# Optimization experiments

Measured on AMD Instinct MI355X. Metric: run time of the kernel, lower is better.

## Reference

```python
import math
import jax, jax.numpy as jnp
from jax import lax

D_MODEL = 1024
BATCH = 8
SEQ = 4096
DEPTH = 1

GRID_W = 64
CTX_LEN = 256
N_MOD = 9
FFN_DIM = 2816
RMS_EPS = 1e-6
S5_WIDTH = 512
S5_GROUP = 16
S5_GROUPS = S5_WIDTH // S5_GROUP
S5_STATE = 64
RWKV_WIDTH = 512
RWKV_HEAD = 64
RWKV_HEADS = RWKV_WIDTH // RWKV_HEAD
DECAY_LORA = 64
AAA_LORA = 64
GATE_LORA = 128
LN_X_EPS = 64e-5
CONV_K = 3
IN_COLS = S5_WIDTH + 3 * RWKV_WIDTH + 2 * DECAY_LORA + 2 * AAA_LORA + GATE_LORA + 2 * D_MODEL


def rmsnorm(x, g):
    xf = x.astype(jnp.float32)
    y = xf * lax.rsqrt(jnp.mean(xf * xf, axis=-1, keepdims=True) + RMS_EPS)
    return (y * g.astype(jnp.float32)).astype(x.dtype)


def modulate(x, g, shift, scale):
    return rmsnorm(x, g) * (1.0 + scale) + shift


def half_ffn(x, mod, j, g, w_gate, w_up, w_down):
    h = modulate(x, g, mod[3 * j], mod[3 * j + 1])
    y = (jax.nn.silu(h @ w_gate) * (h @ w_up)) @ w_down
    return x + 0.5 * mod[3 * j + 2] * y


def centred_conv(x, w, rows):
    b, n, ch = x.shape
    img = x.reshape(b, rows, n // rows, ch)
    out = lax.conv_general_dilated(img, w[:, :, None, :].astype(x.dtype), window_strides=(1, 1), padding='SAME',
                                   dimension_numbers=('NHWC', 'HWIO', 'NHWC'), feature_group_count=ch)
    return out.reshape(b, n, ch)


def _cmul(ar, ai, br, bi):
    return ar * br - ai * bi, ar * bi + ai * br


def _s5_combine(e1, e2):
    a1r, a1i, b1r, b1i = e1
    a2r, a2i, b2r, b2i = e2
    ar, ai = _cmul(a2r, a2i, a1r, a1i)
    br, bi = _cmul(a2r, a2i, b1r, b1i)
    return ar, ai, br + b2r, bi + b2i


def s5_scan(u, lam_re, lam_im, log_dt, b_re, b_im, c_re, c_im, h0_re, h0_im, reverse):
    f32 = jnp.float32
    lam_re = lam_re.astype(f32)
    lam_im = lam_im.astype(f32)
    dt = jnp.exp(log_dt.astype(f32))[:, None]
    mag = jnp.exp(dt * lam_re)
    ab_re = mag * jnp.cos(dt * lam_im)
    ab_im = mag * jnp.sin(dt * lam_im)
    den = lam_re * lam_re + lam_im * lam_im
    z_re = ((ab_re - 1.0) * lam_re + ab_im * lam_im) / den
    z_im = (ab_im * lam_re - (ab_re - 1.0) * lam_im) / den
    bb_re, bb_im = _cmul(z_re[..., None], z_im[..., None], b_re.astype(f32), b_im.astype(f32))
    if reverse:
        u = u[:, ::-1]
    xr = jnp.einsum('blgi,gpi->lbgp', u, bb_re)
    xi = jnp.einsum('blgi,gpi->lbgp', u, bb_im)
    hr, hi = _cmul(ab_re, ab_im, h0_re, h0_im)
    xr = xr.at[0].add(hr)
    xi = xi.at[0].add(hi)
    n = u.shape[1]
    a_re = jnp.broadcast_to(ab_re, (n, 1) + ab_re.shape)
    a_im = jnp.broadcast_to(ab_im, (n, 1) + ab_im.shape)
    _, _, s_re, s_im = lax.associative_scan(_s5_combine, (a_re, a_im, xr, xi), axis=0)
    y = jnp.einsum('lbgp,gip->blgi', s_re, c_re.astype(f32)) - jnp.einsum('lbgp,gip->blgi', s_im, c_im.astype(f32))
    if reverse:
        y = y[:, ::-1]
    return y, s_re[-1], s_im[-1]


def rwkv_step(S, inp):
    r, w, k, v, aa, bb = inp
    sa = jnp.einsum('bhij,bhj->bhi', S, aa)
    S = S * w[:, :, None, :] + sa[..., None] * bb[:, :, None, :] + v[..., None] * k[:, :, None, :]
    return S, jnp.einsum('bhij,bhj->bhi', S, r)


def rwkv_scan(r, w, k, v, aa, bb, S0, reverse):
    xs = (r.transpose(1, 0, 2, 3), w.transpose(1, 0, 2, 3), k.transpose(1, 0, 2, 3),
          v.transpose(1, 0, 2, 3), aa.transpose(1, 0, 2, 3), bb.transpose(1, 0, 2, 3))
    S, ys = lax.scan(rwkv_step, S0, xs, reverse=reverse)
    return ys.transpose(1, 0, 2, 3), S


def zero_states(b):
    zs = jnp.zeros((b, S5_GROUPS, S5_STATE), jnp.float32)
    zr = jnp.zeros((b, RWKV_HEADS, RWKV_HEAD, RWKV_HEAD), jnp.float32)
    return (zs, zs, zs, zs, zr, zr)


def token_mixers(h, rows, init, p, need_out):
    b, n, _ = h.shape
    f32 = jnp.float32
    proj = h @ p['w_in']
    o1 = S5_WIDTH
    o2 = o1 + 3 * RWKV_WIDTH
    o3 = o2 + 2 * DECAY_LORA
    o4 = o3 + 2 * AAA_LORA
    o5 = o4 + GATE_LORA
    o6 = o5 + D_MODEL
    u = proj[..., :o1].astype(f32)
    rkv = proj[..., o1:o2]
    wd = proj[..., o2:o3].astype(f32).reshape(b, n, 2, DECAY_LORA)
    ad = proj[..., o3:o4].astype(f32).reshape(b, n, 2, AAA_LORA)
    gd = proj[..., o4:o5].astype(f32)
    gate_a = proj[..., o5:o6]
    gate_b = proj[..., o6:]

    ug = u.reshape(b, n, S5_GROUPS, S5_GROUP)
    ya_f, sf_re, sf_im = s5_scan(ug, p['s5_A_re'][0], p['s5_A_im'][0], p['s5_log_dt'][0], p['s5_B_re'][0],
                                 p['s5_B_im'][0], p['s5_C_re'][0], p['s5_C_im'][0], init[0], init[1], False)
    ya_b, sb_re, sb_im = s5_scan(ug, p['s5_A_re'][1], p['s5_A_im'][1], p['s5_log_dt'][1], p['s5_B_re'][1],
                                 p['s5_B_im'][1], p['s5_C_re'][1], p['s5_C_im'][1], init[2], init[3], True)

    rkv = centred_conv(rkv, p['rwkv_conv'], rows).astype(f32)
    r, k, v = jnp.split(rkv, 3, axis=-1)
    w_log = p['rwkv_w0'] + jnp.einsum('bldr,drc->bldc', jnp.tanh(wd), p['rwkv_w2'])
    decay = jnp.exp(-jnp.exp(-jax.nn.softplus(-w_log) - 0.5))
    iclr = jax.nn.sigmoid(p['rwkv_a0'] + jnp.einsum('bldr,drc->bldc', ad, p['rwkv_a2']))
    g = jax.nn.sigmoid(gd) @ p['rwkv_g2']

    def heads(t):
        return t.reshape(t.shape[:-1] + (RWKV_HEADS, RWKV_HEAD))

    kk = heads(k * p['rwkv_k_k'])
    kk = kk * lax.rsqrt(jnp.sum(kk * kk, axis=-1, keepdims=True) + 1e-12)
    k_t = heads(k[:, :, None] * (1.0 + (iclr - 1.0) * p['rwkv_k_a']))
    a_h = heads(iclr)
    d_h = heads(decay)
    rh = heads(r)
    vh = heads(v)
    yb_f, S_f = rwkv_scan(rh, d_h[:, :, 0], k_t[:, :, 0], vh, -kk, kk * a_h[:, :, 0], init[4], False)
    yb_b, S_b = rwkv_scan(rh, d_h[:, :, 1], k_t[:, :, 1], vh, -kk, kk * a_h[:, :, 1], init[5], True)
    states = (sf_re, sf_im, sb_re, sb_im, S_f, S_b)
    if not need_out:
        return None, states

    ya = (ya_f + ya_b).reshape(b, n, S5_WIDTH) + p['s5_D'] * u
    ya = jax.nn.gelu(ya)
    ya = ya * jax.nn.sigmoid(ya @ p['s5_w_glu'])

    yb = yb_f + yb_b
    mu = jnp.mean(yb, axis=-1, keepdims=True)
    var = jnp.mean(jnp.square(yb - mu), axis=-1, keepdims=True)
    yb = ((yb - mu) * lax.rsqrt(var + LN_X_EPS)).reshape(b, n, RWKV_WIDTH) * p['rwkv_ln_g'] + p['rwkv_ln_b']
    bonus = jnp.sum(jnp.sum(rh[:, :, None] * k_t * p['rwkv_r_k'], axis=-1, keepdims=True), axis=2) * vh
    yb = yb + bonus.reshape(b, n, RWKV_WIDTH)
    yb = (yb * g) @ p['rwkv_w_o']

    merged = jax.nn.sigmoid(gate_a) * (ya @ p['s5_w_proj']) + jax.nn.sigmoid(gate_b) * yb
    return merged.astype(h.dtype) @ p['w_out'], states


def setup_inputs(seed: int = 0) -> dict:
    key = jax.random.key(seed)
    ks = iter(jax.random.split(key, 48))

    def nrm(shape, scale):
        return scale * jax.random.normal(next(ks), shape, jnp.float32)

    D = D_MODEL
    G, P, GS = S5_GROUPS, S5_STATE, S5_GROUP
    W = RWKV_WIDTH
    x = nrm((BATCH, SEQ, D), 1.0)
    c = nrm((BATCH, D), 1.0)
    ctx = nrm((BATCH, CTX_LEN, D), 1.0)
    c_ctx = nrm((D,), 1.0)
    w_mod = nrm((DEPTH, D, N_MOD * D), 0.5 * D ** -0.5)
    b_mod = nrm((DEPTH, N_MOD * D), 0.01)
    norm_g = 1.0 + nrm((DEPTH, 3, D), 0.02)
    ffn_w_gate = nrm((DEPTH, 2, D, FFN_DIM), D ** -0.5)
    ffn_w_up = nrm((DEPTH, 2, D, FFN_DIM), D ** -0.5)
    ffn_w_down = nrm((DEPTH, 2, FFN_DIM, D), FFN_DIM ** -0.5)
    w_in = nrm((DEPTH, D, IN_COLS), D ** -0.5)
    n_idx = jnp.arange(P, dtype=jnp.float32)
    s5_A_re = -0.5 + nrm((DEPTH, 2, G, P), 0.01)
    s5_A_im = math.pi * n_idx + nrm((DEPTH, 2, G, P), 0.01)
    s5_log_dt = jax.random.uniform(next(ks), (DEPTH, 2, G), jnp.float32, math.log(1e-3), math.log(1e-1))
    s5_B_re = nrm((DEPTH, 2, G, P, GS), (2.0 * GS) ** -0.5)
    s5_B_im = nrm((DEPTH, 2, G, P, GS), (2.0 * GS) ** -0.5)
    s5_C_re = nrm((DEPTH, 2, G, GS, P), P ** -0.5)
    s5_C_im = nrm((DEPTH, 2, G, GS, P), P ** -0.5)
    s5_D = nrm((DEPTH, S5_WIDTH), 1.0)
    s5_w_glu = nrm((DEPTH, S5_WIDTH, S5_WIDTH), S5_WIDTH ** -0.5)
    s5_w_proj = nrm((DEPTH, S5_WIDTH, D), S5_WIDTH ** -0.5)
    rwkv_conv = nrm((DEPTH, CONV_K, CONV_K, 3 * W), 0.1).at[:, 1, 1].add(1.0)
    ramp = jnp.linspace(0.0, 1.0, W, dtype=jnp.float32)
    rwkv_w0 = -6.0 + 7.0 * ramp ** 0.8 + nrm((DEPTH, 2, W), 0.1)
    rwkv_w2 = nrm((DEPTH, 2, DECAY_LORA, W), 0.1 * DECAY_LORA ** -0.5)
    rwkv_a0 = nrm((DEPTH, 2, W), 0.1)
    rwkv_a2 = nrm((DEPTH, 2, AAA_LORA, W), AAA_LORA ** -0.5)
    rwkv_g2 = nrm((DEPTH, GATE_LORA, W), GATE_LORA ** -0.5)
    rwkv_k_k = 0.85 + nrm((DEPTH, W), 0.02)
    rwkv_k_a = 1.0 + nrm((DEPTH, W), 0.02)
    rwkv_r_k = nrm((DEPTH, RWKV_HEADS, RWKV_HEAD), 0.1)
    rwkv_ln_g = 1.0 + nrm((DEPTH, W), 0.02)
    rwkv_ln_b = nrm((DEPTH, W), 0.01)
    rwkv_w_o = nrm((DEPTH, W, D), W ** -0.5)
    w_out = nrm((DEPTH, D, D), D ** -0.5)
    final_g = 1.0 + nrm((D,), 0.02)
# ... rest of the reference not shown
```

## Files before the change

### kernel.hip

```cpp
#include <hip/hip_runtime.h>
#include <hip/hip_cooperative_groups.h>
#include <cstdio>
#include <cstdint>
namespace cg = cooperative_groups;

namespace pg8 {
#define PG8_LAS __attribute__((address_space(3)))
typedef unsigned short bf16_t;
typedef short bf16x8 __attribute__((ext_vector_type(8)));
typedef float f32x4 __attribute__((ext_vector_type(4)));
typedef unsigned u32x4 __attribute__((ext_vector_type(4)));
typedef unsigned u32x2 __attribute__((ext_vector_type(2)));
constexpr int BM = 256, BK = 64, HALF = 128, HTB = HALF * BK * 2, STAGE_BYTES = 8 * HTB, NXCD = 8, WGM = 8;

__host__ __device__ __forceinline__ int lds_byte(int r, int c) { const int st = (r >> 4) * 2 + (c >> 5), rr = r & 15, cc = c & 31, ob = rr * 64 + cc * 2; return st * 1024 + (ob ^ (((ob >> 9) & 1) << 5)); }
__host__ __device__ __forceinline__ void stage_rc(int b, int& R, int& C) { const int st = b / 1024, sb = b % 1024, swz = sb ^ (((sb >> 9) & 1) << 5); R = (st >> 1) * 16 + swz / 64; C = (st & 1) * 32 + (swz % 64) / 2; }
__host__ __device__ __forceinline__ int perm32(int rho) { const int n = rho >> 4, i = rho & 15; return 8 * (i >> 2) + 4 * n + (i & 3); }

struct Unit { int pm, pn; };
struct Gemm { const bf16_t* A; const bf16_t* Bt; int M, N, K; };

struct StaticOrder {
    int nM, nN, nwg, G, c;
    __host__ __device__ void init(int M, int N, int G_, int c_) { nM = M / BM; nN = N / BM; nwg = nM * nN; G = G_; c = c_; }
// ... 224 lines not shown
        if (sum == G) break;
        __builtin_amdgcn_s_sleep(1);
        if ((++sp & 255u) == 0u) { if (xb_ld(&bar[XB_TMO])) break; if (sp > XB_SPIN_CAP) { atomicAdd(&bar[XB_TMO], 1u); break; } }
    }
    nloc = mine > 0u ? mine : 1u; nx = cnt > 0u ? cnt : 1u;
}
__device__ __forceinline__ void xcd_barrier(const XcdBarrier& b) {
    asm volatile("s_waitcnt vmcnt(0)" ::: "memory");
    __syncthreads();
    if (threadIdx.x == 0) {
        unsigned* bar = b.bar;
        __builtin_amdgcn_s_waitcnt(0);
        unsigned nloc = b.st[0], nx = b.st[1];
        if (nloc == 0u) { xcd_barrier_complete(bar, b.x, nloc, nx); b.st[0] = nloc; b.st[1] = nx; }
        const unsigned old = xb_add(&bar[XB_XSUB(b.x)], 1u);
        const unsigned gen = old / nloc;
        if (old + 1u == (gen + 1u) * nloc) {
            __builtin_amdgcn_fence(__ATOMIC_RELEASE, "agent");
            asm volatile("s_waitcnt vmcnt(0)" ::: "memory");
            const unsigned og = xb_add(&bar[XB_TOP], 1u);
            const unsigned tg = og / nx;
            if (og + 1u == (tg + 1u) * nx) xb_add(&bar[XB_TOPGEN], 1u);
            else XB_SPIN(xb_ld(&bar[XB_TOPGEN]) == tg, bar);
            __builtin_amdgcn_fence(__ATOMIC_ACQUIRE, "agent");
            xb_add(&bar[XB_XGEN(b.x)], 1u);
            asm volatile("s_waitcnt vmcnt(0)" ::: "memory");
        } else {
            XB_SPIN(xb_ld(&bar[XB_XGEN(b.x)]) == gen, bar);
            __builtin_amdgcn_fence(__ATOMIC_ACQUIRE, "agent");
            asm volatile("s_waitcnt vmcnt(0)" ::: "memory");
        }
    }
    __syncthreads();
}

struct EpiGU {
    static constexpr bool PERM = true;
    bf16_t* O;
    __device__ __forceinline__ void operator()(f32x4 (&acc)[2][2][4][2], const Unit& u, int wr, int wc, int fr, int fq) const {
        asm volatile("" : "+v"(fr), "+v"(fq));
        const int row0 = u.pm * 256 + wr * 64 + fr, col0 = (u.pn * 256 + wc * 32 + 8 * fq) >> 1;
#pragma unroll
        for (int ai = 0; ai < 2; ++ai)
#pragma unroll
            for (int m = 0; m < 4; ++m) { bf16_t* rowp = O + (size_t)(row0 + ai * 128 + m * 16) * FF + col0;
#pragma unroll
                for (int bj = 0; bj < 2; ++bj) { const f32x4 g = acc[ai][bj][m][0], up = acc[ai][bj][m][1];
                    u32x2 w; w.x = pk2(siluf_(g[0]) * up[0], siluf_(g[1]) * up[1]); w.y = pk2(siluf_(g[2]) * up[2], siluf_(g[3]) * up[3]);
                    *(u32x2*)(rowp + bj * 64) = w; } }
    }
};
struct EpiRes {
    static constexpr bool PERM = false;
    const float* srcx; float* dstx; const float* srcc; float* dstc; const float* mod; float scale;
    __device__ __forceinline__ void operator()(f32x4 (&acc)[2][2][4][2], const Unit& u, int wr, int wc, int fr, int fq) const {
        asm volatile("" : "+v"(fr), "+v"(fq));
        const int rowt = u.pm * 256; const bool isx = rowt < TX;
        const int bi = isx ? (rowt >> 12) : 8;
        const float* src = isx ? srcx : srcc - (size_t)TX * D; float* dst = isx ? dstx : dstc - (size_t)TX * D;
        const int row0 = rowt + wr * 64 + fr, col0 = u.pn * 256 + wc * 32 + 4 * fq;
#pragma unroll
        for (int bj = 0; bj < 2; ++bj)
#pragma unroll
            for (int n = 0; n < 2; ++n) { const f32x4 mv = *(const f32x4*)(mod + (size_t)bi * NMODC + col0 + bj * 128 + n * 16) * scale;
#pragma unroll
                for (int ai = 0; ai < 2; ++ai)
#pragma unroll
                    for (int m = 0; m < 4; ++m) acc[ai][bj][m][n] *= mv; }
        f32x4 cur[4], nxt[4];
#pragma unroll
        for (int q = 0; q < 4; ++q) cur[q] = *(const f32x4*)(src + (size_t)row0 * D + col0 + (q >> 1) * 128 + (q & 1) * 16);
#pragma unroll
        for (int g = 0; g < 8; ++g) {
            const int ai = g >> 2, m = g & 3;
            if (g < 7) { const size_t rn = (size_t)(row0 + ((g + 1) >> 2) * 128 + ((g + 1) & 3) * 16) * D + col0;
#pragma unroll
                for (int q = 0; q < 4; ++q) nxt[q] = *(const f32x4*)(src + rn + (q >> 1) * 128 + (q & 1) * 16); }
            const size_t ro = (size_t)(row0 + ai * 128 + m * 16) * D + col0;
#pragma unroll
            for (int q = 0; q < 4; ++q) *(f32x4*)(dst + ro + (q >> 1) * 128 + (q & 1) * 16) = cur[q] + acc[ai][q >> 1][m][q & 1];
#pragma unroll
            for (int q = 0; q < 4; ++q) cur[q] = nxt[q];
        }
    }
};
struct EpiIn {
    static constexpr bool PERM = true;
    bf16_t *U, *RKVP, *LA;
    __device__ __forceinline__ void operator()(f32x4 (&acc)[2][2][4][2], const Unit& u, int wr, int wc, int fr, int fq) const {
        asm volatile("" : "+v"(fr), "+v"(fq));
        const int row0 = u.pm * 256 + wr * 64 + fr;
#pragma unroll
        for (int bj = 0; bj < 2; ++bj) {
            const int c0 = u.pn * 256 + bj * 128 + wc * 32 + 8 * fq;
            if (c0 >= 2432) continue;
            bf16_t* base; int ld, cc, act = 0;
            if (c0 < 512) { base = U; ld = 512; cc = c0; }
            else if (c0 < 2048) { base = RKVP; ld = 1536; cc = c0 - 512; }
            else { base = LA; ld = 384; cc = c0 - 2048; act = (cc < 128) ? 1 : (cc < 256 ? 0 : 2); }
#pragma unroll
            for (int ai = 0; ai < 2; ++ai)
#pragma unroll
                for (int m = 0; m < 4; ++m) {
                    float v[8];
#pragma unroll
                    for (int j = 0; j < 4; ++j) { v[j] = acc[ai][bj][m][0][j]; v[4 + j] = acc[ai][bj][m][1][j]; }
                    if (act == 1) {
#pragma unroll
                        for (int j = 0; j < 8; ++j) v[j] = tanhf_(v[j]);
                    } else if (act == 2) {
// ... 43 lines not shown
template <int MODE> struct EpiBf {
    static constexpr bool PERM = true;
    bf16_t* O; int ld; const bf16_t* aux; int ldaux;
    __device__ __forceinline__ void operator()(f32x4 (&acc)[2][2][4][2], const Unit& u, int wr, int wc, int fr, int fq) const {
        asm volatile("" : "+v"(fr), "+v"(fq));
        const int row0 = u.pm * 256 + wr * 64 + fr, col0 = u.pn * 256 + wc * 32 + 8 * fq;
        const int auxc = (MODE == 3) ? 1024 + col0 : col0;
        u32x4 ca[2], co[2], na[2], no[2];
        if (MODE >= 1) {
#pragma unroll
            for (int bj = 0; bj < 2; ++bj) { ca[bj] = *(const u32x4*)(aux + (size_t)row0 * ldaux + auxc + bj * 128);
                if (MODE == 3) co[bj] = *(const u32x4*)(O + (size_t)row0 * ld + col0 + bj * 128); }
        }
#pragma unroll
        for (int g = 0; g < 8; ++g) {
            const int ai = g >> 2, m = g & 3;
            const size_t row = (size_t)(row0 + ai * 128 + m * 16);
            if (MODE >= 1 && g < 7) { const size_t rn = (size_t)(row0 + ((g + 1) >> 2) * 128 + ((g + 1) & 3) * 16);
#pragma unroll
                for (int bj = 0; bj < 2; ++bj) { na[bj] = *(const u32x4*)(aux + rn * ldaux + auxc + bj * 128);
                    if (MODE == 3) no[bj] = *(const u32x4*)(O + rn * ld + col0 + bj * 128); } }
#pragma unroll
            for (int bj = 0; bj < 2; ++bj) {
                float v[8];
#pragma unroll
                for (int j = 0; j < 4; ++j) { v[j] = acc[ai][bj][m][0][j]; v[4 + j] = acc[ai][bj][m][1][j]; }
                if (MODE == 0) {
#pragma unroll
                    for (int j = 0; j < 8; ++j) v[j] = sigmoidf_(v[j]);
                } else if (MODE == 1) {
                    float a[8]; unpack8(ca[bj], a);
#pragma unroll
                    for (int j = 0; j < 8; ++j) v[j] = a[j] * sigmoidf_(v[j]);
                } else if (MODE == 2) {
                    float a[8]; unpack8(ca[bj], a);
#pragma unroll
                    for (int j = 0; j < 8; ++j) v[j] = a[j] * v[j];
                } else {
                    float a[8], o[8]; unpack8(ca[bj], a); unpack8(co[bj], o);
#pragma unroll
                    for (int j = 0; j < 8; ++j) v[j] = o[j] + a[j] * v[j];
                }
                *(u32x4*)(O + row * ld + col0 + bj * 128) = pack8(v);
            }
            if (MODE >= 1) {
#pragma unroll
                for (int bj = 0; bj < 2; ++bj) { ca[bj] = na[bj]; if (MODE == 3) co[bj] = no[bj]; }
            }
        }
    }
};

template <class Epi>
__device__ __forceinline__ void run_gemm(unsigned char* smem, const bf16_t* A, const bf16_t* Bt, int M, int N, int K, const Epi& E) {
    pg8::Gemm g; g.A = A; g.Bt = Bt; g.M = M; g.N = N; g.K = K;
    pg8::StaticOrder S; S.init(M, N, gridDim.x, bid_l());
    pg8::gemm_phase<Epi, pg8::StaticOrder>((PG8_LAS unsigned char*)smem, g, S, E);
}

__device__ __forceinline__ void tconv_job(unsigned char* smem, const float* src, int K, int ldsrc, int c0, int ncols, bf16_t* dst, int mode, int& base) {
    float* tile = (float*)smem;
    const int G = gridDim.x, bid = bid_l(), tid = tid_l();
    const int ntn = ncols / 64, ntk = K / 64, ntiles = ntn * ntk;
    int t = (bid - (base % G) + G) % G;
    for (; t < ntiles; t += G) {
        const int tk = t / ntn, tn = t % ntn, k0 = tk * 64, n0 = tn * 64;
        {
            const int r = tid >> 4, c4 = tid & 15;
#pragma unroll
            for (int i = 0; i < 2; ++i) {
                const f32x4 v = *(const f32x4*)(src + (size_t)(k0 + r + 32 * i) * ldsrc + c0 + n0 + 4 * c4);
                float* tp = tile + (r + 32 * i) * 65 + 4 * c4; tp[0] = v[0]; tp[1] = v[1]; tp[2] = v[2]; tp[3] = v[3];
            }
        }
        __syncthreads();
        {
            const int n = tid >> 3, k8 = tid & 7;
            float v[8];
#pragma unroll
            for (int j = 0; j < 8; ++j) v[j] = tile[(8 * k8 + j) * 65 + n];
            const int ng = n0 + n;
            const int row = (mode == 0) ? ng : ((ng >> 2) * 8 + (ng & 3) + (mode == 2 ? 4 : 0));
            *(u32x4*)(dst + (size_t)row * K + k0 + 8 * k8) = pack8(v);
        }
        __syncthreads();
    }
    base += ntiles;
}

__device__ __forceinline__ void phase0(KP kp_, unsigned char* smem) {
    KP_LAUNDER(kp, kp_);
    unsigned char* ws = kp->ws;
    const int G = gridDim.x, bid = bid_l(), tid = tid_l();
    const int gtid = bid * NTHR + tid, gthreads = G * NTHR;
    int base = 0;
    for (int l = 0; l < 2; ++l) {
        bf16_t* wgu = (bf16_t*)(ws + (l == 0 ? OFF_WGU1 : OFF_WGU2));
        tconv_job(smem, kp->w_gate + (size_t)l * D * FF, D, FF, 0, FF, wgu, 1, base);
        tconv_job(smem, kp->w_up + (size_t)l * D * FF, D, FF, 0, FF, wgu, 2, base);
        tconv_job(smem, kp->w_down + (size_t)l * FF * D, FF, D, 0, D, (bf16_t*)(ws + (l == 0 ? OFF_WD1 : OFF_WD2)), 0, base);
    }
    tconv_job(smem, kp->w_in, D, INC, 0, 2432, (bf16_t*)(ws + OFF_WIN1), 0, base);
    tconv_job(smem, kp->w_in, D, INC, 2432, 2048, (bf16_t*)(ws + OFF_WGATE), 0, base);
    tconv_job(smem, kp->s5_w_glu, 512, 512, 0, 512, (bf16_t*)(ws + OFF_WGLU), 0, base);
    tconv_job(smem, kp->s5_w_proj, 512, D, 0, D, (bf16_t*)(ws + OFF_WPROJ), 0, base);
    tconv_job(smem, kp->rwkv_w_o, 512, D, 0, D, (bf16_t*)(ws + OFF_WO), 0, base);
    tconv_job(smem, kp->w_out, D, D, 0, D, (bf16_t*)(ws + OFF_WOUT), 0, base);
    { unsigned* z = (unsigned*)(ws + OFF_WIN1 + (size_t)2432 * D * 2); for (int i = gtid; i < 128 * D / 2; i += gthreads) z[i] = 0u; }
    { bf16_t* wl = (bf16_t*)(ws + OFF_WLORA);
      for (int i = gtid; i < 2560 * 384; i += gthreads) {
          const int n = i / 384, k = i - n * 384, seg = n >> 9, c = n & 511; float v = 0.f;
          if (seg == 0) { if (k < 64) v = kp->rwkv_w2[(size_t)(0 * 64 + k) * 512 + c]; }
          else if (seg == 1) { if (k >= 64 && k < 128) v = kp->rwkv_w2[(size_t)(1 * 64 + k - 64) * 512 + c]; }
          else if (seg == 2) { if (k >= 128 && k < 192) v = kp->rwkv_a2[(size_t)(0 * 64 + k - 128) * 512 + c]; }
          else if (seg == 3) { if (k >= 192 && k < 256) v = kp->rwkv_a2[(size_t)(1 * 64 + k - 192) * 512 + c]; }
          else { if (k >= 256) v = kp->rwkv_g2[(size_t)(k - 256) * 512 + c]; }
          wl[i] = (bf16_t)f2bf(v);
      } }
    { float* abar = (float*)(ws + OFF_S5A); bf16_t* bb = (bf16_t*)(ws + OFF_S5B); bf16_t* cc = (bf16_t*)(ws + OFF_S5C);
      for (int i = gtid; i < 2 * 32 * 64; i += gthreads) {
          const int dg = i >> 6, pp = i & 63;
          const float lre = kp->s5_A_re[i], lim = kp->s5_A_im[i], dt = expf(kp->s5_log_dt[dg]);
          const float mag = expf(dt * lre), abr = mag * cosf(dt * lim), abi = mag * sinf(dt * lim);
          const float den = lre * lre + lim * lim;
          const float zr = ((abr - 1.0f) * lre + abi * lim) / den, zi = (abi * lre - (abr - 1.0f) * lim) / den;
          abar[2 * i] = abr; abar[2 * i + 1] = abi;
          for (int k = 0; k < 16; ++k) {
              const float br = kp->s5_B_re[(size_t)i * 16 + k], bi = kp->s5_B_im[(size_t)i * 16 + k];
              bb[((size_t)dg * 128 + pp) * 16 + k] = (bf16_t)f2bf(zr * br - zi * bi);
              bb[((size_t)dg * 128 + 64 + pp) * 16 + k] = (bf16_t)f2bf(zr * bi + zi * br);
              cc[((size_t)dg * 16 + k) * 128 + 2 * pp] = (bf16_t)f2bf(kp->s5_C_re[((size_t)dg * 16 + k) * 64 + pp]);
              cc[((size_t)dg * 16 + k) * 128 + 2 * pp + 1] = (bf16_t)f2bf(-kp->s5_C_im[((size_t)dg * 16 + k) * 64 + pp]);
          }
      } }
    { float* sc = (float*)smem;
      float* red = sc + 9 * 1024;
      float* MOD = (float*)(ws + OFF_MOD);
      __syncthreads();
      for (int i = tid; i < 9 * 1024; i += NTHR) { const float v = (i < 8 * 1024) ? kp->c[i] : kp->c_ctx[i - 8 * 1024]; sc[i] = siluf_(v); }
      __syncthreads();
      const int kg = tid >> 5, col = tid & 31;
      for (int slab = bid; slab < NMODC / 32; slab += G) {
          const int n0 = slab * 32;
          float a[9];
#pragma unroll
          for (int r = 0; r < 9; ++r) a[r] = 0.f;
          for (int k = kg; k < 1024; k += 16) {
              const float w = kp->w_mod[(size_t)k * NMODC + n0 + col];
#pragma unroll
              for (int r = 0; r < 9; ++r) a[r] += sc[r * 1024 + k] * w;
          }
#pragma unroll
          for (int r = 0; r < 9; ++r) red[(kg * 9 + r) * 32 + col] = a[r];
          __syncthreads();
          if (tid < 288) { const int r = tid >> 5, cl = tid & 31; float s = kp->b_mod[n0 + cl];
#pragma unroll
              for (int q = 0; q < 16; ++q) s += red[(q * 9 + r) * 32 + cl];
              MOD[(size_t)r * NMODC + n0 + cl] = s; }
          __syncthreads();
      } }
}

__device__ __forceinline__ void norm_phase(const float* srcx, const float* srcc, int nrows, const float* g, const float* MOD, int shift_idx, bf16_t* dst) {
    const int tidl = tid_l(); const int wave = tidl >> 6, lane = tidl & 63;
    const int gw = bid_l() * 8 + wave, nw = gridDim.x * 8;
    f32x4 gv[4];
#pragma unroll
    for (int i = 0; i < 4; ++i) gv[i] = *(const f32x4*)(g + lane * 4 + 256 * i);
    f32x4 v[4], s0[4], s1[4], nv[4], n0[4], n1[4];
#define NP_LOAD(V, S0, S1, r) do { const float* src_ = ((r) < TX) ? srcx + (size_t)(r) * D : srcc + (size_t)((r) - TX) * D; \
        const int bi_ = ((r) < TX) ? ((r) >> 12) : 8; const float* sh_ = MOD + (size_t)bi_ * NMODC + shift_idx * 1024; \
        _Pragma("unroll") for (int i = 0; i < 4; ++i) { V[i] = *(const f32x4*)(src_ + lane * 4 + 256 * i); S0[i] = *(const f32x4*)(sh_ + lane * 4 + 256 * i); S1[i] = *(const f32x4*)(sh_ + 1024 + lane * 4 + 256 * i); } } while (0)
    if (gw < nrows) NP_LOAD(v, s0, s1, gw);
    for (int r = gw; r < nrows; r += nw) {
        const int rn = r + nw;
        if (rn < nrows) NP_LOAD(nv, n0, n1, rn);
        float ss = 0.f;
#pragma unroll
        for (int i = 0; i < 4; ++i) ss += v[i][0] * v[i][0] + v[i][1] * v[i][1] + v[i][2] * v[i][2] + v[i][3] * v[i][3];
        ss = wave_sum(ss);
        const float rstd = rsqrtf(ss * (1.0f / 1024.0f) + 1e-6f);
#pragma unroll
        for (int i = 0; i < 4; ++i) {
            const f32x4 o = v[i] * rstd * gv[i] * (s1[i] + 1.0f) + s0[i];
            u32x2 w; w.x = pk2(o[0], o[1]); w.y = pk2(o[2], o[3]);
            *(u32x2*)(dst + (size_t)r * D + lane * 4 + 256 * i) = w;
        }
#pragma unroll
        for (int i = 0; i < 4; ++i) { v[i] = nv[i]; s0[i] = n0[i]; s1[i] = n1[i]; }
    }
#undef NP_LOAD
}
__device__ __forceinline__ void final_norm_phase(float* io, const float* g) {
    const int tidl = tid_l(); const int wave = tidl >> 6, lane = tidl & 63;
    const int gw = bid_l() * 8 + wave, nw = gridDim.x * 8;
    f32x4 gv[4];
#pragma unroll
    for (int i = 0; i < 4; ++i) gv[i] = *(const f32x4*)(g + lane * 4 + 256 * i);
    f32x4 v[4], nv[4];
#pragma unroll
    for (int i = 0; i < 4; ++i) v[i] = *(const f32x4*)(io + (size_t)gw * D + lane * 4 + 256 * i);
    for (int r = gw; r < TX; r += nw) {
        const int rn = r + nw;
        if (rn < TX) {
#pragma unroll
            for (int i = 0; i < 4; ++i) nv[i] = *(const f32x4*)(io + (size_t)rn * D + lane * 4 + 256 * i);
        }
        float ss = 0.f;
#pragma unroll
        for (int i = 0; i < 4; ++i) ss += v[i][0] * v[i][0] + v[i][1] * v[i][1] + v[i][2] * v[i][2] + v[i][3] * v[i][3];
        ss = wave_sum(ss);
        const float rstd = rsqrtf(ss * (1.0f / 1024.0f) + 1e-6f);
#pragma unroll
        for (int i = 0; i < 4; ++i) *(f32x4*)(io + (size_t)r * D + lane * 4 + 256 * i) = v[i] * rstd * gv[i];
#pragma unroll
        for (int i = 0; i < 4; ++i) v[i] = nv[i];
    }
}
// ... 12 lines not shown
        _Pragma("unroll") for (int dy = 0; dy < 3; ++dy) _Pragma("unroll") for (int dx = 0; dx < 3; ++dx) { \
            const int yy_ = y_ + dy - 1, xx_ = x_ + dx - 1; const bool ok_ = (yy_ >= 0) && (yy_ < H_) && (xx_ >= 0) && (xx_ < W_); \
            const int row_ = ok_ ? rowbase_ + yy_ * W_ + xx_ : t_; VM |= ok_ ? (1u << (dy * 3 + dx)) : 0u; \
            TP[dy * 3 + dx] = *(const u32x2*)(RKVP + (size_t)row_ * 1536 + ch_); \
            WT[dy * 3 + dx] = *(const f32x4*)(rwkv_conv + (size_t)(dy * 3 + dx) * 1536 + ch_); } } while (0)
    if (gw < TT * 6) CV_LOAD(tp, wt, vm, gw);
    for (int task = gw; task < TT * 6; task += nw) {
        const int tnx = task + nw;
        if (tnx < TT * 6) CV_LOAD(ntp, nwt, nvm, tnx);
        const int t = task / 6, grp = task - t * 6, ch = grp * 256 + lane * 4;
        float a[4] = {0.f, 0.f, 0.f, 0.f};
#pragma unroll
        for (int q = 0; q < 9; ++q) { const float m = ((vm >> q) & 1u) ? 1.0f : 0.0f; const f32x4 cw = wt[q] * m;
            a[0] += bflo(tp[q].x) * cw[0]; a[1] += bfhi(tp[q].x) * cw[1]; a[2] += bflo(tp[q].y) * cw[2]; a[3] += bfhi(tp[q].y) * cw[3]; }
        u32x2 o; o.x = pk2(a[0], a[1]); o.y = pk2(a[2], a[3]);
        *(u32x2*)(RKV + (size_t)t * 1536 + ch) = o;
        if (grp == 2 || grp == 3) {
            const f32x4 kk = *(const f32x4*)(rwkv_k_k + ch - 512);
            const float k0 = bflo(o.x) * kk[0], k1 = bfhi(o.x) * kk[1], k2 = bflo(o.y) * kk[2], k3 = bfhi(o.y) * kk[3];
            float s = k0 * k0 + k1 * k1 + k2 * k2 + k3 * k3;
            s += __shfl_xor(s, 1); s += __shfl_xor(s, 2); s += __shfl_xor(s, 4); s += __shfl_xor(s, 8);
            if ((lane & 15) == 0) KN[(size_t)t * 8 + ((ch - 512) >> 6)] = rsqrtf(s + 1e-12f);
        }
#pragma unroll
        for (int q = 0; q < 9; ++q) { tp[q] = ntp[q]; wt[q] = nwt[q]; }
        vm = nvm;
    }
#undef CV_LOAD
}

__device__ __forceinline__ int scan_row(int dir, int b, int s) {
    if (s < CTXL) { const int n = dir ? (CTXL - 1 - s) : s; return TX + b * CTXL + n; }
    const int s2 = s - CTXL; const int n = dir ? (SEQ - 1 - s2) : s2; return b * SEQ + n;
}
constexpr int NCHUNK = (CTXL + SEQ) / 16;
constexpr int L_RB = 0;
constexpr int L_VB = 40960;
constexpr int L_YS = 45056;
constexpr int L_S5 = 49152;
constexpr int S5_WB = 14592 + 4096 + 4096;

struct PSet { u32x2 r, k, lw, a; float kn; unsigned v; };

__device__ __forceinline__ void scan_phase(KP kp_, unsigned char* smem) {
    KP_LAUNDER(kp, kp_); unsigned char* ws = kp->ws;
    const int tid = tid_l(), wave = __builtin_amdgcn_readfirstlane(tid >> 6), lane = tid & 63, wg = bid_l();
    bf16_t* YB = (bf16_t*)(ws + A_TAIL + (size_t)2 * TX * 512 * 2);
    float* RB = (float*)(smem + L_RB); float* VB = (float*)(smem + L_VB); float* YS = (float*)(smem + L_YS);
    const int rc = wg >> 1, half = wg & 1, rdir = rc >> 6, rb = (rc >> 3) & 7, rh = rc & 7;
    bf16_t* ybo = YB + (size_t)rdir * TX * 512 + rh * 64 + half * 32 + (tid & 31);
    const int yj = tid >> 5;
#define YSTORE(ci, buf) do { if ((ci) * 16 >= CTXL) { const size_t row = (size_t)scan_row(rdir, rb, (ci) * 16 + yj); ybo[row * 512] = (bf16_t)f2bf(YS[(buf) * 512 + tid]); } } while (0)
    if (wave < 4) {
        __builtin_amdgcn_s_setprio(3);
        f32x2 S2[4];
#pragma unroll
        for (int i = 0; i < 4; ++i) S2[i] = (f32x2){0.f, 0.f};
        const int crow = wave * 8 + (lane >> 3), ccg = lane & 7;
        __syncthreads();
        for (int ci = 0; ci < NCHUNK; ++ci) {
            const int buf = ci & 1;
            const float* rbp = RB + (buf * 16) * 5 * 64 + ccg * 8;
            const float* vbp = VB + buf * 512 + crow;
            f32x4 cw[10], nw[10]; float cv, nv = 0.f;
#pragma unroll
            for (int q = 0; q < 10; ++q) cw[q] = *(const f32x4*)(rbp + (q >> 1) * 64 + (q & 1) * 4);
            cv = vbp[0];
            float yk0 = 0.f, yk1 = 0.f;
#pragma unroll
            for (int j = 0; j < 16; ++j) {
                if (j < 15) {
#pragma unroll
                    for (int q = 0; q < 10; ++q) nw[q] = *(const f32x4*)(rbp + (j + 1) * 320 + (q >> 1) * 64 + (q & 1) * 4);
                    nv = vbp[(j + 1) * 32];
                }
                const f32x2 vi2 = (f32x2){cv, cv};
                f32x2 d0 = S2[0] * (f32x2){cw[4][0], cw[4][1]}; d0 = S2[1] * (f32x2){cw[4][2], cw[4][3]} + d0;
                f32x2 d1 = S2[2] * (f32x2){cw[5][0], cw[5][1]}; d1 = S2[3] * (f32x2){cw[5][2], cw[5][3]} + d1;
                const f32x2 t0 = S2[0] * (f32x2){cw[0][0], cw[0][1]} + vi2 * (f32x2){cw[2][0], cw[2][1]};
                const f32x2 t1 = S2[1] * (f32x2){cw[0][2], cw[0][3]} + vi2 * (f32x2){cw[2][2], cw[2][3]};
                const f32x2 t2 = S2[2] * (f32x2){cw[1][0], cw[1][1]} + vi2 * (f32x2){cw[3][0], cw[3][1]};
                const f32x2 t3 = S2[3] * (f32x2){cw[1][2], cw[1][3]} + vi2 * (f32x2){cw[3][2], cw[3][3]};
                d0 = d0 + d1;
                const float sa = sum8(d0.x + d0.y);
                const f32x2 sa2 = (f32x2){sa, sa};
                S2[0] = sa2 * (f32x2){cw[6][0], cw[6][1]} + t0;
                S2[1] = sa2 * (f32x2){cw[6][2], cw[6][3]} + t1;
                S2[2] = sa2 * (f32x2){cw[7][0], cw[7][1]} + t2;
                S2[3] = sa2 * (f32x2){cw[7][2], cw[7][3]} + t3;
                f32x2 e0 = S2[0] * (f32x2){cw[8][0], cw[8][1]}; e0 = S2[1] * (f32x2){cw[8][2], cw[8][3]} + e0;
                f32x2 e1 = S2[2] * (f32x2){cw[9][0], cw[9][1]}; e1 = S2[3] * (f32x2){cw[9][2], cw[9][3]} + e1;
                e0 = e0 + e1;
                const float y = sum8(e0.x + e0.y);
                if (j < 8) yk0 = (ccg == j) ? y : yk0; else yk1 = (ccg == j - 8) ? y : yk1;
                if (j < 15) {
#pragma unroll
                    for (int q = 0; q < 10; ++q) cw[q] = nw[q];
                    cv = nv;
                }
            }
            YS[buf * 512 + ccg * 32 + crow] = yk0; YS[buf * 512 + (8 + ccg) * 32 + crow] = yk1;
            __syncthreads();
            YSTORE(ci, buf);
        }
        __builtin_amdgcn_s_setprio(0);
    } else if (wave < 6) {
        const bf16_t* U = (const bf16_t*)(ws + A_U);
        bf16_t* YA = (bf16_t*)(ws + A_TAIL);
        const int sc = (wg * 2 + (wave - 4)) & 511, sdir = (sc >> 8) & 1, sb = (sc >> 5) & 7, sg = sc & 31;
        float s_sr = 0.f, s_si = 0.f; u32x4 su[4];
        float* XL = (float*)(smem + L_S5 + (wave - 4) * S5_WB); unsigned* SBU = (unsigned*)((unsigned char*)XL + 10240); const bf16_t* SBF = (const bf16_t*)SBU;
        const bf16_t* s5bb = (const bf16_t*)(ws + OFF_S5B) + (size_t)(sdir * 32 + sg) * 128 * 16;
        const bf16_t* s5cc = (const bf16_t*)(ws + OFF_S5C) + (size_t)(sdir * 32 + sg) * 16 * 128;
        const float* ab = (const float*)(ws + OFF_S5A) + (size_t)((sdir * 32 + sg) * 64 + lane) * 2;
        const float s_are = ab[0], s_aim = ab[1];
        const int n = lane & 15, q = lane >> 4;
        bf16_t* CL = (bf16_t*)((unsigned char*)XL + 14592); bf16_t* BL = CL + 2048;
#pragma unroll
        for (int i = 0; i < 4; ++i) { *(u32x4*)(CL + (lane + 64 * i) * 8) = *(const u32x4*)(s5cc + (lane + 64 * i) * 8);
            *(u32x4*)(BL + (lane + 64 * i) * 8) = *(const u32x4*)(s5bb + (lane + 64 * i) * 8); }
        const u32x4 s5mask = (lane < 32) ? (u32x4){0xffffffffu, 0xffffffffu, 0xffffffffu, 0xffffffffu} : (u32x4){0u, 0u, 0u, 0u};
#define S5_LOAD(Q, ci) do { const int ci_ = (ci) < NCHUNK ? (ci) : NCHUNK - 1; \
        const size_t row = (size_t)scan_row(sdir, sb, ci_ * 16 + n); (Q) = *(const u32x4*)(U + row * 512 + sg * 16 + 8 * (q & 1)); } while (0)
#define CFENCE() asm volatile("" ::: "memory")
        S5_LOAD(su[0], 0); S5_LOAD(su[1], 1); S5_LOAD(su[2], 2); S5_LOAD(su[3], 3);
        __syncthreads();
#define S5_BODY(XPH) \
            _Pragma("unroll") for (int dd = 0; dd < 4; ++dd) { \
                const int ci = cc + dd; const int buf = dd & 1; \
                const bf16x8 au = __builtin_bit_cast(bf16x8, su[dd] & s5mask); \
                _Pragma("unroll") for (int nb = 0; nb < 8; ++nb) { \
                    const bf16x8 bop = *(const bf16x8*)(BL + (16 * nb + n) * 16 + 8 * (q & 1)); \
                    const f32x4 xa = __builtin_amdgcn_mfma_f32_16x16x32_bf16(au, bop, (f32x4){0.f, 0.f, 0.f, 0.f}, 0, 0, 0); \
                    *(f32x4*)(XL + (16 * nb + n) * 20 + 4 * q) = xa; } \
                S5_LOAD(su[dd], ci + 4); \
                CFENCE(); \
                { f32x4 xr[4], xi[4]; \
                  _Pragma("unroll") for (int i = 0; i < 4; ++i) { xr[i] = *(const f32x4*)(XL + lane * 20 + 4 * i); xi[i] = *(const f32x4*)(XL + (64 + lane) * 20 + 4 * i); } \
                  _Pragma("unroll") for (int t = 0; t < 16; ++t) { \
                      const float nr = s_are * s_sr - s_aim * s_si + xr[t >> 2][t & 3]; \
                      const float ni = s_are * s_si + s_aim * s_sr + xi[t >> 2][t & 3]; \
                      s_sr = nr; s_si = ni; \
                      if (XPH) SBU[t * 68 + lane] = pk2(nr, ni); } } \
                CFENCE(); \
                if (XPH) { \
                    f32x4 ya = (f32x4){0.f, 0.f, 0.f, 0.f}; \
                    _Pragma("unroll") for (int ks = 0; ks < 4; ++ks) { \
                        const bf16x8 ay = *(const bf16x8*)(SBF + n * 136 + 32 * ks + 8 * q); \
                        const bf16x8 cop = *(const bf16x8*)(CL + n * 128 + 32 * ks + 8 * q); \
                        ya = __builtin_amdgcn_mfma_f32_16x16x32_bf16(ay, cop, ya, 0, 0, 0); } \
                    bf16_t* yo = YA + (size_t)sdir * TX * 512; \
                    _Pragma("unroll") for (int r = 0; r < 4; ++r) { const size_t row = (size_t)scan_row(sdir, sb, ci * 16 + 4 * q + r); yo[row * 512 + sg * 16 + n] = (bf16_t)f2bf(ya[r]); } } \
                CFENCE(); \
                __syncthreads(); \
                if (XPH) { const size_t row = (size_t)scan_row(rdir, rb, ci * 16 + yj); ybo[row * 512] = (bf16_t)f2bf(YS[buf * 512 + tid]); } \
            }
        for (int cc = 0; cc < CTXL / 16; cc += 4) { S5_BODY(false) }
        for (int cc = CTXL / 16; cc < NCHUNK; cc += 4) { S5_BODY(true) }
// ... 69 lines not shown
        if (tn < TX) PP_LOAD(nx, tn);
        {
            float f[8], b[8], u[8], o[8];
            unpack8(c[0], f); unpack8(c[1], b); unpack8(c[2], u);
#pragma unroll
            for (int j = 0; j < 8; ++j) o[j] = geluf_(f[j] + b[j] + dD[j] * u[j]);
            *(u32x4*)(U + (size_t)t * 512 + c8) = pack8(o);
        }
        {
            float f[8], b[8], r[8], k[8], v[8], af[8], ab[8], g[8], o[8];
            unpack8(c[3], f); unpack8(c[4], b); unpack8(c[5], r); unpack8(c[6], k); unpack8(c[7], v); unpack8(c[8], af); unpack8(c[9], ab); unpack8(c[10], g);
            float s = 0.f, bs = 0.f;
#pragma unroll
            for (int j = 0; j < 8; ++j) { f[j] += b[j]; s += f[j];
                const float kt = k[j] * ((1.0f + (af[j] - 1.0f) * ka[j]) + (1.0f + (ab[j] - 1.0f) * ka[j]));
                bs += r[j] * kt * rk[j]; }
            s = sum8(s); bs = sum8(bs);
            const float mu = s * (1.0f / 64.0f);
            float q = 0.f;
#pragma unroll
            for (int j = 0; j < 8; ++j) { const float dlt = f[j] - mu; q += dlt * dlt; }
            q = sum8(q);
            const float rstd = rsqrtf(q * (1.0f / 64.0f) + 64e-5f);
#pragma unroll
            for (int j = 0; j < 8; ++j) o[j] = (((f[j] - mu) * rstd) * lg[j] + lb[j] + bs * v[j]) * g[j];
            *(u32x4*)(G + (size_t)t * 512 + c8) = pack8(o);
        }
#pragma unroll
        for (int i = 0; i < 11; ++i) c[i] = nx[i];
    }
#undef PP_LOAD
}

__global__ void __launch_bounds__(NTHR, 2) fwd_megakernel(Params p_unused) {
    extern __shared__ __attribute__((aligned(16))) unsigned char smem[];
    cg::grid_group grid = cg::this_grid();
    KP kp0 = (KP)__builtin_amdgcn_kernarg_segment_ptr();
#define PH_BEGIN KP_LAUNDER(kp, kp0); unsigned char* ws = kp->ws; const float* MOD = (const float*)(ws + OFF_MOD); float* XC1 = (float*)(ws + OFF_XC1); (void)MOD; (void)XC1;

    volatile LAS unsigned* bst = (volatile LAS unsigned*)((LAS unsigned char*)smem + 131072);
    if (threadIdx.x < 2) bst[threadIdx.x] = 0u;
    { KP_LAUNDER(kpb, kp0); unsigned* bw = (unsigned*)(kpb->ws + OFF_BAR);
      if (blockIdx.x == 0) for (int i = threadIdx.x; i < XCD_BAR_WORDS; i += NTHR) bw[i] = 0u; }
    __syncthreads();
    phase0(kp0, smem);
    grid.sync();
    { KP_LAUNDER(kpb, kp0); (void)xcd_barrier_post((unsigned*)(kpb->ws + OFF_BAR), bst); }
#define GRID_BAR() do { KP_LAUNDER(kpb, kp0); XcdBarrier xb_; xb_.bar = (unsigned*)(kpb->ws + OFF_BAR); xb_.x = xb_xcc_id(); \
        xb_.st = (volatile LAS unsigned*)((LAS unsigned char*)smem + 131072); xcd_barrier(xb_); } while (0)
    { PH_BEGIN norm_phase(kp->x, kp->ctx, TT, kp->norm_g, MOD, 0, (bf16_t*)(ws + A_R0)); }
    GRID_BAR();
    { PH_BEGIN EpiGU e; e.O = (bf16_t*)(ws + A_ACT); run_gemm(smem, (const bf16_t*)(ws + A_R0), (const bf16_t*)(ws + OFF_WGU1), TT, 2 * FF, D, e); }
    GRID_BAR();
    { PH_BEGIN EpiRes e; e.srcx = kp->x; e.dstx = kp->out; e.srcc = kp->ctx; e.dstc = XC1; e.mod = MOD + 2 * 1024; e.scale = 0.5f;
      run_gemm(smem, (const bf16_t*)(ws + A_ACT), (const bf16_t*)(ws + OFF_WD1), TT, D, FF, e); }
    GRID_BAR();
    { PH_BEGIN norm_phase(kp->out, XC1, TT, kp->norm_g + 1024, MOD, 3, (bf16_t*)(ws + A_R0)); }
    GRID_BAR();
    { PH_BEGIN EpiIn e; e.U = (bf16_t*)(ws + A_U); e.RKVP = (bf16_t*)(ws + A_TAIL); e.LA = (bf16_t*)(ws + A_LA);
      run_gemm(smem, (const bf16_t*)(ws + A_R0), (const bf16_t*)(ws + OFF_WIN1), TT, 2560, D, e); }
    GRID_BAR();
    { PH_BEGIN EpiLora e; e.wsb = ws; e.w0 = kp->rwkv_w0; e.a0 = kp->rwkv_a0;
      run_gemm(smem, (const bf16_t*)(ws + A_LA), (const bf16_t*)(ws + OFF_WLORA), TT, 2560, 384, e); }
    conv_phase(kp0);
    GRID_BAR();
    scan_phase(kp0, smem);
    GRID_BAR();
    post_phase(kp0);
    { PH_BEGIN norm_phase(kp->out, XC1, TX, kp->norm_g + 1024, MOD, 3, (bf16_t*)(ws + A_LW)); }
    GRID_BAR();
    { PH_BEGIN EpiBf<0> e; e.O = (bf16_t*)(ws + A_TAIL); e.ld = 2048; e.aux = nullptr; e.ldaux = 0;
      run_gemm(smem, (const bf16_t*)(ws + A_LW), (const bf16_t*)(ws + OFF_WGATE), TX, 2048, D, e); }
    { PH_BEGIN EpiBf<1> e; e.O = (bf16_t*)(ws + A_R0); e.ld = 512; e.aux = (const bf16_t*)(ws + A_U); e.ldaux = 512;
      run_gemm(smem, (const bf16_t*)(ws + A_U), (const bf16_t*)(ws + OFF_WGLU), TX, 512, 512, e); }
    GRID_BAR();
    { PH_BEGIN EpiBf<2> e; e.O = (bf16_t*)(ws + A_RKV); e.ld = 1024; e.aux = (const bf16_t*)(ws + A_TAIL); e.ldaux = 2048;
      run_gemm(smem, (const bf16_t*)(ws + A_R0), (const bf16_t*)(ws + OFF_WPROJ), TX, D, 512, e); }
    { PH_BEGIN EpiBf<3> e; e.O = (bf16_t*)(ws + A_RKV); e.ld = 1024; e.aux = (const bf16_t*)(ws + A_TAIL); e.ldaux = 2048;
      run_gemm(smem, (const bf16_t*)(ws + A_G), (const bf16_t*)(ws + OFF_WO), TX, D, 512, e); }
    GRID_BAR();
    { PH_BEGIN EpiRes e; e.srcx = kp->out; e.dstx = kp->out; e.srcc = XC1; e.dstc = XC1; e.mod = MOD + 5 * 1024; e.scale = 1.0f;
      run_gemm(smem, (const bf16_t*)(ws + A_RKV), (const bf16_t*)(ws + OFF_WOUT), TX, D, D, e); }
    GRID_BAR();
    { PH_BEGIN norm_phase(kp->out, XC1, TX, kp->norm_g + 2048, MOD, 6, (bf16_t*)(ws + A_R0)); }
    GRID_BAR();
    { PH_BEGIN EpiGU e; e.O = (bf16_t*)(ws + A_ACT); run_gemm(smem, (const bf16_t*)(ws + A_R0), (const bf16_t*)(ws + OFF_WGU2), TX, 2 * FF, D, e); }
    GRID_BAR();
    { PH_BEGIN EpiRes e; e.srcx = kp->out; e.dstx = kp->out; e.srcc = XC1; e.dstc = XC1; e.mod = MOD + 8 * 1024; e.scale = 0.5f;
      run_gemm(smem, (const bf16_t*)(ws + A_ACT), (const bf16_t*)(ws + OFF_WD2), TX, D, FF, e); }
    GRID_BAR();
    { PH_BEGIN final_norm_phase(kp->out, kp->final_g); }
}

extern "C" void kernel_launch(void* const* d_in, const int* in_sizes, int n_in, void* d_out, int out_size, void* d_ws, size_t ws_size, hipStream_t stream) {
    static int grid_blocks = 0;
    if (grid_blocks == 0) {
        if (n_in != 35 || out_size != TX * D || ws_size < WS_NEED) { fprintf(stderr, "kernel_launch: unexpected shapes n_in %d out %d ws %zu\n", n_in, out_size, ws_size); grid_blocks = -1; return; }
        int dev = 0, cus = 0, per_cu = 0;
        hipGetDevice(&dev);
        hipDeviceGetAttribute(&cus, hipDeviceAttributeMultiprocessorCount, dev);
        hipFuncSetAttribute((const void*)fwd_megakernel, hipFuncAttributeMaxDynamicSharedMemorySize, LDS_BYTES);
        hipOccupancyMaxActiveBlocksPerMultiprocessor(&per_cu, (const void*)fwd_megakernel, NTHR, LDS_BYTES);
        if (per_cu < 1) { fprintf(stderr, "kernel_launch: occupancy query says %d blocks per CU\n", per_cu); per_cu = 1; }
        (void)hipGetLastError();
        grid_blocks = cus;
        if (grid_blocks != 256) fprintf(stderr, "kernel_launch: %d CUs; the scan phase is laid out for 256 workgroups\n", grid_blocks);
        grid_blocks = 256;
    }
    if (grid_blocks < 0) return;
    Params p{};
    const float** pp = (const float**)&p;
    for (int i = 0; i < 35; ++i) pp[i] = (const float*)d_in[i];
    p.out = (float*)d_out; p.ws = (unsigned char*)d_ws;
    void* args[] = {&p};
    hipError_t e = hipLaunchCooperativeKernel((const void*)fwd_megakernel, dim3(grid_blocks), dim3(NTHR), args, LDS_BYTES, stream);
    if (e != hipSuccess) fprintf(stderr, "cooperative launch failed: %s (grid %d)\n", hipGetErrorString(e), grid_blocks);
}
```

Measured before the change: 3.170 ms.

## Overlap context-row down-projection GEMM with latent-row norm across workgroup subsets

Splits the first down-projection GEMM into a latent-row part run by all workgroups and a context-row tail run by 32 workgroups. The other 224 workgroups run the RMSNorm/modulate for the latent rows at the same time, and the context rows are normalised in a separate phase afterwards. The aim is to hide the small context GEMM tile count behind useful norm work, at the cost of an extra grid barrier. It also removes the s_setprio raise around the scan waves.

```diff
diff --git a/kernel.hip b/kernel.hip
--- a/kernel.hip
+++ b/kernel.hip
@@ -300,10 +300,10 @@
 };
 struct EpiRes {
     static constexpr bool PERM = false;
-    const float* srcx; float* dstx; const float* srcc; float* dstc; const float* mod; float scale;
+    const float* srcx; float* dstx; const float* srcc; float* dstc; const float* mod; float scale; int rowoff;
     __device__ __forceinline__ void operator()(f32x4 (&acc)[2][2][4][2], const Unit& u, int wr, int wc, int fr, int fq) const {
         asm volatile("" : "+v"(fr), "+v"(fq));
-        const int rowt = u.pm * 256; const bool isx = rowt < TX;
+        const int rowt = u.pm * 256 + rowoff; const bool isx = rowt < TX;
         const int bi = isx ? (rowt >> 12) : 8;
         const float* src = isx ? srcx : srcc - (size_t)TX * D; float* dst = isx ? dstx : dstc - (size_t)TX * D;
         const int row0 = rowt + wr * 64 + fr, col0 = u.pn * 256 + wc * 32 + 4 * fq;
@@ -453,9 +453,9 @@
 };
 
 template <class Epi>
-__device__ __forceinline__ void run_gemm(unsigned char* smem, const bf16_t* A, const bf16_t* Bt, int M, int N, int K, const Epi& E) {
+__device__ __forceinline__ void run_gemm(unsigned char* smem, const bf16_t* A, const bf16_t* Bt, int M, int N, int K, const Epi& E, int G = 0, int c = -1) {
     pg8::Gemm g; g.A = A; g.Bt = Bt; g.M = M; g.N = N; g.K = K;
-    pg8::StaticOrder S; S.init(M, N, gridDim.x, bid_l());
+    pg8::StaticOrder S; S.init(M, N, G > 0 ? G : (int)gridDim.x, c >= 0 ? c : bid_l());
     pg8::gemm_phase<Epi, pg8::StaticOrder>((PG8_LAS unsigned char*)smem, g, S, E);
 }
 
@@ -562,9 +562,9 @@
       } }
 }
 
-__device__ __forceinline__ void norm_phase(const float* srcx, const float* srcc, int nrows, const float* g, const float* MOD, int shift_idx, bf16_t* dst) {
+__device__ __forceinline__ void norm_phase(const float* srcx, const float* srcc, int nrows, const float* g, const float* MOD, int shift_idx, bf16_t* dst, int rbeg = 0, int wgi = -1, int wgn = 0) {
     const int tidl = tid_l(); const int wave = tidl >> 6, lane = tidl & 63;
-    const int gw = bid_l() * 8 + wave, nw = gridDim.x * 8;
+    const int gw = rbeg + (wgi >= 0 ? wgi : bid_l()) * 8 + wave, nw = (wgn > 0 ? wgn : (int)gridDim.x) * 8;
     f32x4 gv[4];
 #pragma unroll
     for (int i = 0; i < 4; ++i) gv[i] = *(const f32x4*)(g + lane * 4 + 256 * i);
@@ -683,7 +683,6 @@
     const int yj = tid >> 5;
 #define YSTORE(ci, buf) do { if ((ci) * 16 >= CTXL) { const size_t row = (size_t)scan_row(rdir, rb, (ci) * 16 + yj); ybo[row * 512] = (bf16_t)f2bf(YS[(buf) * 512 + tid]); } } while (0)
     if (wave < 4) {
-        __builtin_amdgcn_s_setprio(3);
         f32x2 S2[4];
 #pragma unroll
         for (int i = 0; i < 4; ++i) S2[i] = (f32x2){0.f, 0.f};
@@ -734,7 +733,6 @@
             __syncthreads();
             YSTORE(ci, buf);
         }
-        __builtin_amdgcn_s_setprio(0);
     } else if (wave < 6) {
         const bf16_t* U = (const bf16_t*)(ws + A_U);
         bf16_t* YA = (bf16_t*)(ws + A_TAIL);
@@ -910,10 +908,17 @@
     GRID_BAR();
     { PH_BEGIN EpiGU e; e.O = (bf16_t*)(ws + A_ACT); run_gemm(smem, (const bf16_t*)(ws + A_R0), (const bf16_t*)(ws + OFF_WGU1), TT, 2 * FF, D, e); }
     GRID_BAR();
-    { PH_BEGIN EpiRes e; e.srcx = kp->x; e.dstx = kp->out; e.srcc = kp->ctx; e.dstc = XC1; e.mod = MOD + 2 * 1024; e.scale = 0.5f;
-      run_gemm(smem, (const bf16_t*)(ws + A_ACT), (const bf16_t*)(ws + OFF_WD1), TT, D, FF, e); }
-    GRID_BAR();
-    { PH_BEGIN norm_phase(kp->out, XC1, TT, kp->norm_g + 1024, MOD, 3, (bf16_t*)(ws + A_R0)); }
+    { PH_BEGIN EpiRes e; e.srcx = kp->x; e.dstx = kp->out; e.srcc = kp->ctx; e.dstc = XC1; e.mod = MOD + 2 * 1024; e.scale = 0.5f; e.rowoff = 0;
+      run_gemm(smem, (const bf16_t*)(ws + A_ACT), (const bf16_t*)(ws + OFF_WD1), TX, D, FF, e); }
+    GRID_BAR();
+    if (bid_l() < 32) {
+        PH_BEGIN EpiRes e; e.srcx = kp->x; e.dstx = kp->out; e.srcc = kp->ctx; e.dstc = XC1; e.mod = MOD + 2 * 1024; e.scale = 0.5f; e.rowoff = TX;
+        run_gemm(smem, (const bf16_t*)(ws + A_ACT) + (size_t)TX * FF, (const bf16_t*)(ws + OFF_WD1), TC, D, FF, e, 32, bid_l());
+    } else {
+        PH_BEGIN norm_phase(kp->out, XC1, TX, kp->norm_g + 1024, MOD, 3, (bf16_t*)(ws + A_R0), 0, bid_l() - 32, 224);
+    }
+    GRID_BAR();
+    { PH_BEGIN norm_phase(kp->out, XC1, TT, kp->norm_g + 1024, MOD, 3, (bf16_t*)(ws + A_R0), TX); }
     GRID_BAR();
     { PH_BEGIN EpiIn e; e.U = (bf16_t*)(ws + A_U); e.RKVP = (bf16_t*)(ws + A_TAIL); e.LA = (bf16_t*)(ws + A_LA);
       run_gemm(smem, (const bf16_t*)(ws + A_R0), (const bf16_t*)(ws + OFF_WIN1), TT, 2560, D, e); }
@@ -937,14 +942,14 @@
     { PH_BEGIN EpiBf<3> e; e.O = (bf16_t*)(ws + A_RKV); e.ld = 1024; e.aux = (const bf16_t*)(ws + A_TAIL); e.ldaux = 2048;
       run_gemm(smem, (const bf16_t*)(ws + A_G), (const bf16_t*)(ws + OFF_WO), TX, D, 512, e); }
     GRID_BAR();
-    { PH_BEGIN EpiRes e; e.srcx = kp->out; e.dstx = kp->out; e.srcc = XC1; e.dstc = XC1; e.mod = MOD + 5 * 1024; e.scale = 1.0f;
+    { PH_BEGIN EpiRes e; e.srcx = kp->out; e.dstx = kp->out; e.srcc = XC1; e.dstc = XC1; e.mod = MOD + 5 * 1024; e.scale = 1.0f; e.rowoff = 0;
       run_gemm(smem, (const bf16_t*)(ws + A_RKV), (const bf16_t*)(ws + OFF_WOUT), TX, D, D, e); }
     GRID_BAR();
     { PH_BEGIN norm_phase(kp->out, XC1, TX, kp->norm_g + 2048, MOD, 6, (bf16_t*)(ws + A_R0)); }
     GRID_BAR();
     { PH_BEGIN EpiGU e; e.O = (bf16_t*)(ws + A_ACT); run_gemm(smem, (const bf16_t*)(ws + A_R0), (const bf16_t*)(ws + OFF_WGU2), TX, 2 * FF, D, e); }
     GRID_BAR();
-    { PH_BEGIN EpiRes e; e.srcx = kp->out; e.dstx = kp->out; e.srcc = XC1; e.dstc = XC1; e.mod = MOD + 8 * 1024; e.scale = 0.5f;
+    { PH_BEGIN EpiRes e; e.srcx = kp->out; e.dstx = kp->out; e.srcc = XC1; e.dstc = XC1; e.mod = MOD + 8 * 1024; e.scale = 0.5f; e.rowoff = 0;
       run_gemm(smem, (const bf16_t*)(ws + A_ACT), (const bf16_t*)(ws + OFF_WD2), TX, D, FF, e); }
     GRID_BAR();
     { PH_BEGIN final_norm_phase(kp->out, kp->final_g); }
```

New measurement: 3.135 ms. Within noise of the previous version (-1.1%).
